# Optimization experiments

Hardware: AMD Instinct MI355X
Metric: run time of the kernel (lower is better)

Reference implementation:

```python
"""Hybrid decoder layer with parallel head groups (Hymba-style integration).

One layer = pre-RMSNorm -> single combined input projection whose columns are
partitioned between two head groups that read the same normalised input:
  group A: LFM2/Hymba-style short gated convolution, y = B * conv3(C * u),
           depthwise causal width-3 conv over positions (16 channel groups x 64)
  group B: sliding-window (128) grouped-query attention, 16 query heads /
           2 kv heads, head_dim 64, learned per-head attention sinks
           (gpt-oss style), ALiBi distance penalty, computed in banded
           128-query blocks (each block sees itself and the previous block).
Each group is widened Mamba-block style: its slice of the input projection also
produces a SiLU gate of the group's width, applied after a per-group RMSNorm.
Group outputs are concatenated over head groups -> one output projection ->
residual add. A final RMSNorm closes the trunk.

Inputs:
  x              (BATCH, SEQ, D_MODEL)
  norm_in        (DEPTH, D_MODEL)
  w_in           (DEPTH, D_MODEL, D_IN_PROJ)
  conv_w         (DEPTH, CONV_WIDTH, D_CONV)
  attn_sinks     (DEPTH, N_Q_HEADS)
  norm_conv_out  (DEPTH, D_CONV)
  norm_attn_out  (DEPTH, D_ATTN)
  w_out          (DEPTH, D_MIX, D_MODEL)
  norm_final     (D_MODEL,)
Output: (BATCH, SEQ, D_MODEL)
"""
import jax, jax.numpy as jnp
from jax import lax

D_MODEL = 1024
BATCH = 8
SEQ = 2048
DEPTH = 1

CONV_GROUPS = 16
CONV_GROUP_DIM = 64
D_CONV = CONV_GROUPS * CONV_GROUP_DIM
CONV_WIDTH = 3
N_Q_HEADS = 16
N_KV_HEADS = 2
HEAD_DIM = 64
Q_PER_KV = N_Q_HEADS // N_KV_HEADS
D_ATTN = N_Q_HEADS * HEAD_DIM
D_KV = N_KV_HEADS * HEAD_DIM
WINDOW = 128
BLOCK = 128
D_MIX = D_CONV + D_ATTN
D_IN_PROJ = 4 * D_CONV + 2 * D_ATTN + 2 * D_KV
SPLIT_POINTS = (D_CONV, 2 * D_CONV, 3 * D_CONV, 4 * D_CONV,
                4 * D_CONV + D_ATTN,
                4 * D_CONV + D_ATTN + D_KV,
                4 * D_CONV + D_ATTN + 2 * D_KV)
RMS_EPS = 1e-5


def rms_norm(x, gain):
    xf = x.astype(jnp.float32)
    y = xf * lax.rsqrt(jnp.mean(xf * xf, axis=-1, keepdims=True) + RMS_EPS)
    return (y * gain.astype(jnp.float32)).astype(x.dtype)


def alibi_slopes(n_heads):
    return jnp.exp2(-8.0 * jnp.arange(1, n_heads + 1, dtype=jnp.float32) / n_heads)


def short_conv(u, w):
    k = w[:, None, :].astype(u.dtype)
    return lax.conv_general_dilated(
        u, k, window_strides=(1,), padding=[(CONV_WIDTH - 1, 0)],
        dimension_numbers=("NWC", "WIO", "NWC"), feature_group_count=u.shape[-1])


def sliding_window_attention(q, k, v, sinks):
    bsz, seq, _ = q.shape
    nb = seq // BLOCK
    q = q.reshape(bsz, nb, BLOCK, N_KV_HEADS, Q_PER_KV, HEAD_DIM)
    k = k.reshape(bsz, nb, BLOCK, N_KV_HEADS, HEAD_DIM)
    v = v.reshape(bsz, nb, BLOCK, N_KV_HEADS, HEAD_DIM)
    pad = ((0, 0), (1, 0), (0, 0), (0, 0), (0, 0))
    k_band = jnp.concatenate([jnp.pad(k, pad)[:, :-1], k], axis=2)
    v_band = jnp.concatenate([jnp.pad(v, pad)[:, :-1], v], axis=2)
    scores = jnp.einsum("bnqhgd,bnkhd->bnhgqk", q, k_band).astype(jnp.float32)
    scores = scores * (HEAD_DIM ** -0.5)
    qi = jnp.arange(BLOCK)
    kj = jnp.arange(2 * BLOCK)
    dist = BLOCK + qi[:, None] - kj[None, :]
    key_pos = jnp.arange(nb)[:, None] * BLOCK - BLOCK + kj[None, :]
    valid = ((dist >= 0) & (dist < WINDOW))[None, :, :] & (key_pos >= 0)[:, None, :]
    slopes = alibi_slopes(N_Q_HEADS).reshape(N_KV_HEADS, Q_PER_KV)
    alibi = -slopes[:, :, None, None] * dist.astype(jnp.float32)
    scores = jnp.where(valid[None, :, None, None], scores + alibi[None, None], -jnp.inf)
    sink = sinks.astype(jnp.float32).reshape(N_KV_HEADS, Q_PER_KV)[None, None, :, :, None, None]
    m = jnp.maximum(jnp.max(scores, axis=-1, keepdims=True), sink)
    p = jnp.exp(scores - m)
    denom = jnp.sum(p, axis=-1, keepdims=True) + jnp.exp(sink - m)
    probs = (p / denom).astype(v.dtype)
    out = jnp.einsum("bnhgqk,bnkhd->bnqhgd", probs, v_band)
    return out.reshape(bsz, seq, D_ATTN)


def setup_inputs(seed: int = 0) -> dict:
    key = jax.random.key(seed)
    ks = jax.random.split(key, 10)
    f32 = jnp.float32
    x = jax.random.normal(ks[0], (BATCH, SEQ, D_MODEL), f32)
    norm_in = 1.0 + 0.1 * jax.random.normal(ks[1], (DEPTH, D_MODEL), f32)
    w_in = jax.random.normal(ks[2], (DEPTH, D_MODEL, D_IN_PROJ), f32) * D_MODEL ** -0.5
    conv_w = jax.random.normal(ks[3], (DEPTH, CONV_WIDTH, D_CONV), f32) * CONV_WIDTH ** -0.5
    attn_sinks = jax.random.normal(ks[4], (DEPTH, N_Q_HEADS), f32)
    norm_conv_out = 1.0 + 0.1 * jax.random.normal(ks[5], (DEPTH, D_CONV), f32)
    norm_attn_out = 1.0 + 0.1 * jax.random.normal(ks[6], (DEPTH, D_ATTN), f32)
    w_out = jax.random.normal(ks[7], (DEPTH, D_MIX, D_MODEL), f32) * D_MIX ** -0.5
    norm_final = 1.0 + 0.1 * jax.random.normal(ks[8], (D_MODEL,), f32)
    return {"x": x, "norm_in": norm_in, "w_in": w_in, "conv_w": conv_w,
            "attn_sinks": attn_sinks, "norm_conv_out": norm_conv_out,
            "norm_attn_out": norm_attn_out, "w_out": w_out, "norm_final": norm_final}


def reference(x, norm_in, w_in, conv_w, attn_sinks, norm_conv_out, norm_attn_out, w_out, norm_final):
    for layer in range(DEPTH):
        h = rms_norm(x, norm_in[layer])
        proj = jnp.einsum("bsd,de->bse", h, w_in[layer])
        cb, cc, cu, gate_c, q, k, v, gate_a = jnp.split(proj, SPLIT_POINTS, axis=-1)
        conv_y = cb * short_conv(cc * cu, conv_w[layer])
        conv_y = rms_norm(conv_y, norm_conv_out[layer]) * jax.nn.silu(gate_c)
        attn_y = sliding_window_attention(q, k, v, attn_sinks[layer])
        attn_y = rms_norm(attn_y, norm_attn_out[layer]) * jax.nn.silu(gate_a)
        mixed = jnp.concatenate([conv_y, attn_y], axis=-1)
        x = x + jnp.einsum("bse,ed->bsd", mixed, w_out[layer])
    return rms_norm(x, norm_final)
```

## Files before the change

### kernel.hip

```cpp
#include <hip/hip_runtime.h>
#include <hip/hip_cooperative_groups.h>
#include <cstdio>
#include <cstdint>
namespace cg = cooperative_groups;

#define LAS __attribute__((address_space(3)))
#define XB_TMO      128
#define XB_XCNT(j)  (256  + 64 * (j))
#define XB_XSUB(j)  (1280 + 64 * (j))
#define XB_XGEN(j)  (2304 + 64 * (j))
#define XB_TOP      3328
#define XB_TOPGEN   3392
#define XCD_BAR_WORDS 3456
#define XB_SPIN_CAP (1u << 18)

__device__ __forceinline__ unsigned xb_ld(unsigned* p)              { return __hip_atomic_load(p, __ATOMIC_RELAXED, __HIP_MEMORY_SCOPE_AGENT); }
__device__ __forceinline__ unsigned xb_add(unsigned* p, unsigned v) { return __hip_atomic_fetch_add(p, v, __ATOMIC_RELAXED, __HIP_MEMORY_SCOPE_AGENT); }
__device__ __forceinline__ unsigned xb_xcc_id() { return (unsigned)__builtin_amdgcn_s_getreg((3 << 11) | 20) & 0xFu; }
#define XB_SPIN(cond, bar) do { unsigned _sp = 0; while (cond) { __builtin_amdgcn_s_sleep(1); \
    if ((++_sp & 255u) == 0u) { if (xb_ld(&(bar)[XB_TMO])) break; if (_sp > XB_SPIN_CAP) { atomicAdd(&(bar)[XB_TMO], 1u); break; } } } } while (0)

struct XcdBarrier {
    unsigned* bar; unsigned x; unsigned total;
    volatile LAS unsigned* st;
};

__device__ __forceinline__ XcdBarrier xcd_barrier_post(unsigned* bar, volatile LAS unsigned* st, unsigned total) {
    XcdBarrier b; b.bar = bar; b.x = xb_xcc_id(); b.st = st; b.total = total;
    if (threadIdx.x == 0) (void)xb_add(&bar[XB_XCNT(b.x)], 1u);
    return b;
}
__device__ __forceinline__ void xcd_barrier_complete(unsigned* bar, unsigned x, unsigned& nloc, unsigned& nx, unsigned G) {
    unsigned sum, cnt, mine, sp = 0u;
    for (;;) {
        sum = 0u; cnt = 0u; mine = 0u;
#pragma unroll
        for (unsigned j = 0; j < 16; ++j) { const unsigned c = xb_ld(&bar[XB_XCNT(j)]); sum += c; cnt += (c > 0u) ? 1u : 0u; mine = (j == x) ? c : mine; }
        if (sum == G) break;
        __builtin_amdgcn_s_sleep(1);
        if ((++sp & 255u) == 0u) { if (xb_ld(&bar[XB_TMO])) break; if (sp > XB_SPIN_CAP) { atomicAdd(&bar[XB_TMO], 1u); break; } }
    }
    nloc = mine > 0u ? mine : 1u; nx = cnt > 0u ? cnt : 1u;
}

__device__ __forceinline__ void xcd_barrier(const XcdBarrier& b) {
    asm volatile("s_waitcnt vmcnt(0)" ::: "memory");
    __syncthreads();
    if (threadIdx.x == 0) {
        unsigned* bar = b.bar;
        __builtin_amdgcn_s_waitcnt(0);
        unsigned nloc = b.st[0], nx = b.st[1];
        if (nloc == 0u) { xcd_barrier_complete(bar, b.x, nloc, nx, b.total); b.st[0] = nloc; b.st[1] = nx; }
        const unsigned old = xb_add(&bar[XB_XSUB(b.x)], 1u);
        const unsigned gen = old / nloc;
        if (old + 1u == (gen + 1u) * nloc) {
            __builtin_amdgcn_fence(__ATOMIC_RELEASE, "agent");
            asm volatile("s_waitcnt vmcnt(0)" ::: "memory");
            const unsigned og = xb_add(&bar[XB_TOP], 1u);
            const unsigned tg = og / nx;
            if (og + 1u == (tg + 1u) * nx) xb_add(&bar[XB_TOPGEN], 1u);
            else XB_SPIN(xb_ld(&bar[XB_TOPGEN]) == tg, bar);
            __builtin_amdgcn_fence(__ATOMIC_ACQUIRE, "agent");
            xb_add(&bar[XB_XGEN(b.x)], 1u);
            asm volatile("s_waitcnt vmcnt(0)" ::: "memory");
        } else {
            XB_SPIN(xb_ld(&bar[XB_XGEN(b.x)]) == gen, bar);
            __builtin_amdgcn_fence(__ATOMIC_ACQUIRE, "agent");
            asm volatile("s_waitcnt vmcnt(0)" ::: "memory");
        }
    }
    __syncthreads();
}

typedef unsigned wt_u32x4 __attribute__((ext_vector_type(4)));
typedef float wt_f32x4 __attribute__((ext_vector_type(4)));
__device__ __forceinline__ void st_wt16(void* p, wt_u32x4 v) { asm volatile("global_store_dwordx4 %0, %1, off sc1\n\ts_nop 1" :: "v"(p), "v"(v) : "memory"); }
__device__ __forceinline__ void st_wt16f(void* p, wt_f32x4 v) { asm volatile("global_store_dwordx4 %0, %1, off sc1\n\ts_nop 1" :: "v"(p), "v"(v) : "memory"); }
namespace pg8 {
#define PG8_LAS __attribute__((address_space(3)))
typedef unsigned short bf16_t;
typedef short bf16x8 __attribute__((ext_vector_type(8)));
typedef float f32x4 __attribute__((ext_vector_type(4)));
typedef unsigned u32x4 __attribute__((ext_vector_type(4)));
constexpr int BM = 256, BK = 64, HALF = 128, HTB = HALF * BK * 2  , STAGE_BYTES = 8 * HTB, NXCD = 8, WGM = 8;

__host__ __device__ __forceinline__ int lds_byte(int r, int c) { const int st = (r >> 4) * 2 + (c >> 5), rr = r & 15, cc = c & 31, ob = rr * 64 + cc * 2; return st * 1024 + (ob ^ (((ob >> 9) & 1) << 5)); }
__host__ __device__ __forceinline__ void stage_rc(int b, int& R, int& C) { const int st = b / 1024, sb = b % 1024, swz = sb ^ (((sb >> 9) & 1) << 5); R = (st >> 1) * 16 + swz / 64; C = (st & 1) * 32 + (swz % 64) / 2; }
__host__ __device__ __forceinline__ int perm32(int rho) { const int n = rho >> 4, i = rho & 15; return 8 * (i >> 2) + 4 * n + (i & 3); }

struct Unit { int pm, pn; };
struct Gemm { const bf16_t* A; const bf16_t* Bt; int M, N, K; };

struct StaticOrder {
    int nM, nN, nwg, G, c, base, lim;
    __host__ __device__ void init(int M, int N, int G_, int c_) { nM = M / BM; nN = N / BM; nwg = nM * nN; G = G_; c = c_; base = 0; lim = nwg; }
    __host__ __device__ void window(int b, int l) { base = b; lim = l; }
    __host__ __device__ bool next(int i, Unit& u) const {
        const long L = (long)base + (long)i * G + c; if (L >= lim) return false;
        int wgid = (int)L; { const int q = nwg / NXCD, r = nwg % NXCD, xcd = wgid % NXCD, off = wgid / NXCD; wgid = (xcd < r ? xcd * (q + 1) : r * (q + 1) + (xcd - r) * q) + off; }
        const int nig = WGM * nN, gid = wgid / nig, fm = gid * WGM, gsz = (nM - fm) < WGM ? (nM - fm) : WGM;
        u.pm = fm + ((wgid % nig) % gsz); u.pn = (wgid % nig) / gsz; return true;
    }
    __device__ __forceinline__ void a_ready(const Unit&) const {}
    __device__ __forceinline__ void done(const Unit&) const {}
};

struct ArriveOrder : StaticOrder {
    unsigned* cnt; int first_pn;
    __device__ __forceinline__ void done(const Unit& u) const {
        if (cnt != nullptr && u.pn == first_pn) {
            asm volatile("s_waitcnt vmcnt(0)" ::: "memory");
            if ((threadIdx.x & 63) == 0) __hip_atomic_fetch_add(cnt, 1u, __ATOMIC_RELAXED, __HIP_MEMORY_SCOPE_AGENT);
        }
    }
};

__device__ __forceinline__ unsigned cvt_pk_bf16(float lo, float hi) { unsigned r; asm volatile("v_cvt_pk_bf16_f32 %0, %1, %2" : "=v"(r) : "v"(lo), "v"(hi)); return r; }
typedef unsigned u32x2 __attribute__((ext_vector_type(2)));
constexpr float RMS_EPS = 1e-5f;
__device__ __forceinline__ float silu_f(float g) { return g * __builtin_amdgcn_rcpf(1.0f + __builtin_amdgcn_exp2f(-1.4426950408889634f * g)); }

struct EpiInProj {
    static constexpr bool PERM = false, AFTER_DRAIN = false, MID = false, XPF = false;
    bf16_t *MIX, *QKVG; const float *conv_w, *gain_c; float *SSCT, *HALO, *DEF;
    __device__ __forceinline__ void begin(const Unit& u, PG8_LAS unsigned char* lds) const {}
    __device__ __forceinline__ void mid(f32x4 (&acc)[2][2][4][2], const Unit& u, int wr, int fr, PG8_LAS unsigned char* lds) const {}
    __device__ __forceinline__ void operator()(f32x4 (&acc)[2][2][4][2], const Unit& u, int wr, int wc, int fr, int fq, PG8_LAS unsigned char* lds) const {
        if (u.pn >= 9) {
            const int lane = threadIdx.x & 63, j = u.pn - 9, col = j * 64 + wc * 16 + fq * 4;
            PG8_LAS f32x4* XB = (PG8_LAS f32x4*)(lds + STAGE_BYTES + 2048);
#pragma unroll
            for (int ai = 0; ai < 2; ++ai)
#pragma unroll
                for (int m = 0; m < 4; ++m) acc[ai][0][m][1] *= acc[ai][1][m][0];
            if (fr >= 14) {
// ... 113 lines not shown
struct EpiOutFused {
    static constexpr bool PERM = false, AFTER_DRAIN = true, MID = true, XPF = true;
    const float* x; float* out; const float* SSC; const float* SSA; float* SSF; const float* gF; unsigned* pcnt; unsigned* tmo;
    __device__ __forceinline__ void begin(const Unit& u, PG8_LAS unsigned char* lds) const {
        if (threadIdx.x < 256) { const int row = u.pm * BM + threadIdx.x;
            const float* pc = SSC + (size_t)u.pm * 64 * 256 + threadIdx.x;
            const f32x4 av0 = *(const f32x4*)(SSA + 8 * (size_t)row), av1 = *(const f32x4*)(SSA + 8 * (size_t)row + 4);
            float pv[64];
#pragma unroll
            for (int k = 0; k < 64; ++k) pv[k] = pc[k * 256];
            float c4[4] = {0.f, 0.f, 0.f, 0.f};
#pragma unroll
            for (int k = 0; k < 64; ++k) c4[k & 3] += pv[k];
            const float c = (c4[0] + c4[1]) + (c4[2] + c4[3]);
            const f32x4 av = av0 + av1; const float a = (av[0] + av[1]) + (av[2] + av[3]);
            ((PG8_LAS float*)(lds + STAGE_BYTES))[threadIdx.x] = __builtin_amdgcn_rsqf(c * (1.0f / 1024.0f) + RMS_EPS) * __builtin_amdgcn_sqrtf(a * (1.0f / 1024.0f) + RMS_EPS); }
    }
    __device__ __forceinline__ void mid(f32x4 (&acc)[2][2][4][2], const Unit& u, int wr, int fr, PG8_LAS unsigned char* lds) const {
        const PG8_LAS float* tab = (const PG8_LAS float*)(lds + STAGE_BYTES) + wr * 64 + fr;
#pragma unroll
        for (int ai = 0; ai < 2; ++ai)
#pragma unroll
            for (int m = 0; m < 4; ++m) {
                const float s = tab[ai * HALF + m * 16];
#pragma unroll
                for (int bj = 0; bj < 2; ++bj)
#pragma unroll
                    for (int n = 0; n < 2; ++n) acc[ai][bj][m][n] *= s;
            }
    }
    __device__ __forceinline__ void operator()(f32x4 (&acc)[2][2][4][2], const Unit& u, int wr, int wc, int fr, int fq, PG8_LAS unsigned char* lds) const {}
    __device__ __forceinline__ void fused(f32x4 (&acc)[2][2][4][2], const Unit& u, int wr, int wc, int fr, int fq, PG8_LAS unsigned char* lds, int wid, int lane) const {
        const int col0 = u.pn * BM + wc * 32 + 4 * fq;
#pragma unroll
        for (int ai = 0; ai < 2; ++ai) {
            f32x4 xv[4][2][2]; float ra[4];
#pragma unroll
            for (int m = 0; m < 4; ++m) {
                const int row = u.pm * BM + ai * HALF + wr * 64 + m * 16 + fr;
                const size_t off = (size_t)row * 1024 + col0;
                if (ai == 0 && !(wr == 1 && m == 3)) {
                    const int slot_buf = wr ? (m == 0 ? 6 : m == 1 ? 7 : 2) : (m == 0 ? 4 : m == 1 ? 5 : m == 2 ? 0 : 1);
                    const PG8_LAS unsigned char* xb = lds + slot_buf * HTB + (fr >> 1) * 1024 + (fr & 1) * 8192;
#pragma unroll
                    for (int bj = 0; bj < 2; ++bj)
#pragma unroll
                        for (int n = 0; n < 2; ++n) xv[m][bj][n] = *(const PG8_LAS f32x4*)(xb + 16 * ((wc * 8 + fq + bj * 32 + n * 4) ^ fr));
                } else {
#pragma unroll
                for (int bj = 0; bj < 2; ++bj)
#pragma unroll
                    for (int n = 0; n < 2; ++n) xv[m][bj][n] = __builtin_nontemporal_load((const f32x4*)(x + off + bj * HALF + n * 16));
                }
                { const f32x4 av = *(const f32x4*)(SSA + 8 * (size_t)row) + *(const f32x4*)(SSA + 8 * (size_t)row + 4); ra[m] = (av[0] + av[1]) + (av[2] + av[3]); }
            }
#pragma unroll
            for (int m = 0; m < 4; ++m) {
                const int row = u.pm * BM + ai * HALF + wr * 64 + m * 16 + fr;
                const float r = __builtin_amdgcn_rsqf(ra[m] * (1.0f / 1024.0f) + RMS_EPS);
                float ss = 0.f;
#pragma unroll
                for (int bj = 0; bj < 2; ++bj)
#pragma unroll
                    for (int n = 0; n < 2; ++n) {
                        const f32x4 y = xv[m][bj][n] + acc[ai][bj][m][n] * r;
                        acc[ai][bj][m][n] = y;
                        ss += (y[0] * y[0] + y[1] * y[1]) + (y[2] * y[2] + y[3] * y[3]);
                    }
                ss += __shfl_xor(ss, 16); ss += __shfl_xor(ss, 32);
                if (fq == 0) __hip_atomic_store(SSF + (size_t)row * 16 + u.pn * 4 + wc, ss, __ATOMIC_RELAXED, __HIP_MEMORY_SCOPE_AGENT);
            }
            asm volatile("" ::: "memory");
        }
        asm volatile("s_waitcnt vmcnt(0)" ::: "memory");
        __syncthreads();
        if (threadIdx.x == 0) {
            unsigned* pc = pcnt + 64 * u.pm;
            __hip_atomic_fetch_add(pc, 1u, __ATOMIC_RELAXED, __HIP_MEMORY_SCOPE_AGENT);
            unsigned sp = 0;
            while (__hip_atomic_load(pc, __ATOMIC_RELAXED, __HIP_MEMORY_SCOPE_AGENT) < 4u) {
                __builtin_amdgcn_s_sleep(1);
                if ((++sp & 255u) == 0u) { if (xb_ld(tmo)) break; if (sp > XB_SPIN_CAP) { atomicAdd(tmo, 1u); break; } }
            }
            __builtin_amdgcn_fence(__ATOMIC_ACQUIRE, "agent");
            asm volatile("s_waitcnt vmcnt(0)" ::: "memory");
        }
        __syncthreads();
        PG8_LAS float* tab = (PG8_LAS float*)(lds + STAGE_BYTES);
        if (threadIdx.x < 256) { const f32x4* p = (const f32x4*)(SSF + (size_t)(u.pm * BM + threadIdx.x) * 16);
            const f32x4 a = p[0], b = p[1], c = p[2], d = p[3];
            const float s = ((a[0] + a[1]) + (a[2] + a[3])) + ((b[0] + b[1]) + (b[2] + b[3])) + ((c[0] + c[1]) + (c[2] + c[3])) + ((d[0] + d[1]) + (d[2] + d[3]));
            tab[threadIdx.x] = __builtin_amdgcn_rsqf(s * (1.0f / 1024.0f) + RMS_EPS); }
        __syncthreads();
        f32x4 g[2][2];
#pragma unroll
        for (int bj = 0; bj < 2; ++bj)
#pragma unroll
            for (int n = 0; n < 2; ++n) g[bj][n] = *(const f32x4*)(gF + col0 + bj * HALF + n * 16);
#pragma unroll
        for (int ai = 0; ai < 2; ++ai)
#pragma unroll
            for (int m = 0; m < 4; ++m) {
                const int rl = ai * HALF + wr * 64 + m * 16 + fr;
                const float r = tab[rl];
                const size_t off = (size_t)(u.pm * BM + rl) * 1024 + col0;
#pragma unroll
                for (int bj = 0; bj < 2; ++bj)
#pragma unroll
                    for (int n = 0; n < 2; ++n) *(f32x4*)(out + off + bj * HALF + n * 16) = acc[ai][bj][m][n] * r * g[bj][n];
            }
    }
};

template <class Epi, class Sched, bool ALIGN_EPI = false, bool SP2 = false>
__device__ __forceinline__ void gemm_phase(PG8_LAS unsigned char* lds, const Gemm g, const Sched& S, const Epi& E) {
    const int tid = threadIdx.x, wid = __builtin_amdgcn_readfirstlane(tid >> 6), lane = tid & 63, wr = wid >> 2, wc = wid & 3, fr = lane & 15, fq = lane >> 4;
    const int K = g.K, nt = K / BK;
    unsigned voffA[2], voffB[2];
#pragma unroll
    for (int i = 0; i < 2; ++i) { int R, C; stage_rc(tid * 16 + i * 8192, R, C); const int Rb = Epi::PERM ? ((R & ~31) + perm32(R & 31)) : R;
        voffA[i] = (unsigned)(R * K + C) * 2u; voffB[i] = (unsigned)(Rb * K + C) * 2u; }
    unsigned voffX[2] = {0u, 0u};
    if constexpr (Epi::XPF) {
#pragma unroll
        for (int i = 0; i < 2; ++i) { const int rr = 2 * wid + i; voffX[i] = (unsigned)(rr * 1024 + 4 * (lane ^ rr)) * 4u; } }
    const size_t kstep = (size_t)(BK * 2);
    const size_t hstep = (size_t)HALF * K * 2;
    const size_t tstep = 2 * hstep;
    const unsigned ldsw = (unsigned)wid * 1024u;
    const int aoff = lds_byte(wr * 64 + fr, fq * 8), boff = lds_byte(wc * 32 + fr, fq * 8);
#define PG8_SA(b, h) (((b) * 2 + (h)) * HTB)
#define PG8_SB(b, h) ((4 + (b) * 2 + (h)) * HTB)
#define PG8_STAGE(bufoff, gbase, voff) do { _Pragma("unroll") for (int _i = 0; _i < 2; ++_i) \
        __builtin_amdgcn_global_load_lds((const unsigned*)((const char*)(gbase) + (voff)[_i]), (PG8_LAS unsigned*)(lds + (bufoff) + ldsw + _i * 8192), 16, 0, 0); } while (0)
#define PG8_LDA(dst, b, h) do { _Pragma("unroll") for (int m = 0; m < 4; ++m) _Pragma("unroll") for (int k = 0; k < 2; ++k) dst[m][k] = *(const PG8_LAS bf16x8*)(lds + PG8_SA(b, h) + aoff + m * 2048 + k * 1024); } while (0)
#define PG8_LDB(dst, b, h) do { _Pragma("unroll") for (int n = 0; n < 2; ++n) _Pragma("unroll") for (int k = 0; k < 2; ++k) dst[n][k] = *(const PG8_LAS bf16x8*)(lds + PG8_SB(b, h) + boff + n * 2048 + k * 1024); } while (0)
#define PG8_MMA(ai, bj, At, Bt) do { __builtin_amdgcn_s_setprio(1); _Pragma("unroll") for (int m = 0; m < 4; ++m) _Pragma("unroll") for (int n = 0; n < 2; ++n) _Pragma("unroll") for (int k = 0; k < 2; ++k) \
        acc[ai][bj][m][n] = __builtin_amdgcn_mfma_f32_16x16x32_bf16(Bt[n][k], At[m][k], acc[ai][bj][m][n], 0, 0, 0); __builtin_amdgcn_s_setprio(0); } while (0)
#define PG8_WAIT_V(n) asm volatile("s_waitcnt vmcnt(" #n ")" ::: "memory")
#define PG8_WAIT_L(n) asm volatile("s_waitcnt lgkmcnt(" #n ")" ::: "memory")
#define PG8_BAR __builtin_amdgcn_s_barrier()
#define PG8_SCHED __builtin_amdgcn_sched_barrier(0)
    Unit cur, nxt; int ui = 0;
    if (!S.next(0, cur)) return;
    f32x4 acc[2][2][4][2];
#pragma unroll
    for (int a = 0; a < 2; ++a)
#pragma unroll
        for (int b = 0; b < 2; ++b)
#pragma unroll
            for (int m = 0; m < 4; ++m)
#pragma unroll
                for (int n = 0; n < 2; ++n) acc[a][b][m][n] = (f32x4){0.f, 0.f, 0.f, 0.f};
    bf16x8 At[4][2], B0[2][2], B1[2][2];
    const char* cA = (const char*)g.A + (size_t)cur.pm * tstep; const char* cB = (const char*)g.Bt + (size_t)cur.pn * tstep;
    S.a_ready(cur);
    if constexpr (SP2) {
        PG8_STAGE(PG8_SB(0, 0), cB, voffB); PG8_STAGE(PG8_SB(0, 1), cB + hstep, voffB); PG8_STAGE(PG8_SA(0, 0), cA, voffA); PG8_STAGE(PG8_SA(0, 1), cA + hstep, voffA);
        E.begin(cur, lds);
        if (wr == 1) PG8_BAR;
        PG8_WAIT_V(2); PG8_BAR;
        PG8_STAGE(PG8_SB(1, 0), cB + kstep, voffB); PG8_STAGE(PG8_SA(1, 0), cA + kstep, voffA); PG8_STAGE(PG8_SB(1, 1), cB + hstep + kstep, voffB);
        PG8_WAIT_V(6); PG8_BAR;
    } else {
        PG8_STAGE(PG8_SB(0, 0), cB, voffB); PG8_STAGE(PG8_SA(0, 0), cA, voffA); PG8_STAGE(PG8_SB(0, 1), cB + hstep, voffB); PG8_STAGE(PG8_SA(0, 1), cA + hstep, voffA);
        E.begin(cur, lds);
        if (wr == 1) PG8_BAR;
        PG8_WAIT_V(4); PG8_BAR;
        PG8_STAGE(PG8_SB(1, 0), cB + kstep, voffB); PG8_STAGE(PG8_SA(1, 0), cA + kstep, voffA); PG8_STAGE(PG8_SB(1, 1), cB + hstep + kstep, voffB);
        PG8_WAIT_V(6); PG8_BAR;
    }
    for (;;) {
        const bool has_next = S.next(ui + 1, nxt);
        const char* nA = has_next ? (const char*)g.A + (size_t)nxt.pm * tstep : cA; const char* nB = has_next ? (const char*)g.Bt + (size_t)nxt.pn * tstep : cB;
// ... 51 lines not shown
        if (!has_next) break;
#pragma unroll
        for (int a = 0; a < 2; ++a)
#pragma unroll
            for (int b = 0; b < 2; ++b)
#pragma unroll
                for (int m = 0; m < 4; ++m)
#pragma unroll
                    for (int n = 0; n < 2; ++n) acc[a][b][m][n] = (f32x4){0.f, 0.f, 0.f, 0.f};
        cur = nxt; cA = nA; cB = nB; ++ui;
        E.begin(cur, lds);
        if constexpr (ALIGN_EPI) { if (wr == 1) PG8_BAR; }
    }
    PG8_WAIT_V(0);
    if constexpr (!ALIGN_EPI) { if (wr == 0) PG8_BAR; }
    PG8_BAR;
    if constexpr (Epi::AFTER_DRAIN) { E.fused(acc, cur, wr, wc, fr, fq, lds, wid, lane); S.done(cur); }
#undef PG8_SA
#undef PG8_SB
#undef PG8_STAGE
#undef PG8_LDA
#undef PG8_LDB
#undef PG8_MMA
#undef PG8_WAIT_V
#undef PG8_WAIT_L
#undef PG8_BAR
#undef PG8_SCHED
}
}
constexpr int M = 16384, DM = 1024, NPROJ = 6400, DMIX = 2048, SEQ = 2048;
constexpr int QP = 2304;
constexpr size_t MiB = 1u << 20;
constexpr size_t WS_SSA = 9 * MiB, WS_SSF = 512 * 1024;
constexpr size_t WS_WOUT = 2 * MiB;
constexpr size_t WS_HALO = 6 * MiB;
constexpr size_t WS_DEF = 7 * MiB;
constexpr size_t WS_WIN = 10 * MiB;
constexpr size_t WS_XN = 24 * MiB;
constexpr size_t WS_MIX = 56 * MiB;
constexpr size_t WS_QKVG = 120 * MiB;
constexpr size_t WS_SSC = 192 * MiB;
constexpr size_t WS_END = 196 * MiB;
constexpr int NWAVES = 8;
constexpr int LDS_BYTES = 147456;
typedef unsigned short bf16;
typedef unsigned v4u __attribute__((ext_vector_type(4)));
typedef unsigned v2u __attribute__((ext_vector_type(2)));
typedef float f32x4 __attribute__((ext_vector_type(4)));
typedef float f32x16 __attribute__((ext_vector_type(16)));
typedef short bf16x8 __attribute__((ext_vector_type(8)));
typedef short s16x4 __attribute__((ext_vector_type(4)));
#define LDS_WAIT() asm volatile("s_waitcnt lgkmcnt(0)" ::: "memory")
__device__ __forceinline__ unsigned pk2(float lo, float hi) { return pg8::cvt_pk_bf16(lo, hi); }
__device__ __forceinline__ float bflo(unsigned w) { return __uint_as_float(w << 16); }
__device__ __forceinline__ float bfhi(unsigned w) { return __uint_as_float(w & 0xffff0000u); }
__device__ __forceinline__ float wave_sum(float v) {
#pragma unroll
    for (int o = 1; o < 64; o <<= 1) v += __shfl_xor(v, o);
    return v;
}
__device__ __forceinline__ float silu(float g) { return g * __builtin_amdgcn_rcpf(1.0f + __builtin_amdgcn_exp2f(-1.4426950408889634f * g)); }

__device__ __forceinline__ int win_dst_row(int n) {
    if (n < 4096) { const int s = n >> 10, jc = n & 1023, j = jc >> 6, ch = jc & 63, wc = ch >> 4, fq = (ch >> 2) & 3, i = ch & 3, bj = s >> 1, nn = s & 1;
        return 2304 + 256 * j + 128 * bj + 32 * wc + 16 * nn + 4 * fq + i; }
    const int a = n - 4096, pn = a >> 8, lg = a & 255, bj = lg >> 7, wc = (lg >> 5) & 3, fq = (lg >> 3) & 3, nn = (lg >> 2) & 1, i = lg & 3;
    return 256 * pn + 128 * bj + 32 * wc + 16 * nn + 4 * fq + i;
}
template <bool PERMUTE>
__device__ __forceinline__ void p0_transpose_item(const float* W, int K, int N, bf16* WT, LAS float* scr, int item, int lane) {
    const int nblk = N / 32, kb = item / nblk, nb = item % nblk, k0 = 64 * kb, n0 = 32 * nb;
    float wv[32];
#pragma unroll
    for (int i = 0; i < 32; ++i) wv[i] = __builtin_nontemporal_load(W + (size_t)(k0 + 2 * i + (lane >> 5)) * N + n0 + (lane & 31));
#pragma unroll
    for (int i = 0; i < 32; ++i) scr[(2 * i + (lane >> 5)) * 33 + (lane & 31)] = wv[i];
    LDS_WAIT(); asm volatile("" ::: "memory");
    const int c = lane & 7;
#pragma unroll
    for (int j = 0; j < 4; ++j) { const int n = (lane >> 3) + 8 * j; const LAS float* s = scr + (8 * c) * 33 + n;
        v4u o; o.x = pk2(s[0 * 33], s[1 * 33]); o.y = pk2(s[2 * 33], s[3 * 33]); o.z = pk2(s[4 * 33], s[5 * 33]); o.w = pk2(s[6 * 33], s[7 * 33]);
        const int dr = PERMUTE ? win_dst_row(n0 + n) : (n0 + n);
        if (PERMUTE && n0 < 4096) __builtin_nontemporal_store(o, (v4u*)(WT + (size_t)dr * K + k0 + 8 * c));
        else if (!PERMUTE) st_wt16(WT + (size_t)dr * K + k0 + 8 * c, o);
        else *(v4u*)(WT + (size_t)dr * K + k0 + 8 * c) = o; }
    LDS_WAIT(); asm volatile("" ::: "memory");
}
__device__ __forceinline__ void rms_row_to_bf16(const float* xrow, const float* g, bf16* orow, int lane) {
    const f32x4* xr = (const f32x4*)xrow + lane; const f32x4* gr = (const f32x4*)g + lane;
    f32x4 v[4]; float s = 0.f;
#pragma unroll
    for (int j = 0; j < 4; ++j) { v[j] = xr[64 * j]; s += (v[j].x * v[j].x + v[j].y * v[j].y) + (v[j].z * v[j].z + v[j].w * v[j].w); }
    const float rstd = __builtin_amdgcn_rsqf(wave_sum(s) * (1.f / DM) + pg8::RMS_EPS);
    unsigned long long* o8 = (unsigned long long*)orow + lane;
#pragma unroll
    for (int j = 0; j < 4; ++j) { const f32x4 gg = gr[64 * j]; const f32x4 y = v[j] * rstd * gg;
        o8[64 * j] = (unsigned long long)pk2(y.x, y.y) | ((unsigned long long)pk2(y.z, y.w) << 32); }
}

__device__ __forceinline__ void rms_rows4_to_bf16(const float* xrow, const float* g, bf16* orow, int lane) {
    f32x4 v[4][4]; float s[4];
#pragma unroll
    for (int r = 0; r < 4; ++r) { const f32x4* xr = (const f32x4*)(xrow + (size_t)r * DM) + lane;
#pragma unroll
        for (int j = 0; j < 4; ++j) v[r][j] = __builtin_nontemporal_load(xr + 64 * j); }
#pragma unroll
    for (int r = 0; r < 4; ++r) { float t = 0.f;
#pragma unroll
        for (int j = 0; j < 4; ++j) t += (v[r][j].x * v[r][j].x + v[r][j].y * v[r][j].y) + (v[r][j].z * v[r][j].z + v[r][j].w * v[r][j].w);
        s[r] = t; }
#pragma unroll
    for (int o = 1; o < 64; o <<= 1) {
#pragma unroll
        for (int r = 0; r < 4; ++r) s[r] += __shfl_xor(s[r], o); }
    const f32x4* gr = (const f32x4*)g + lane;
#pragma unroll
    for (int r = 0; r < 4; ++r) { const float rstd = __builtin_amdgcn_rsqf(s[r] * (1.f / DM) + pg8::RMS_EPS);
        unsigned long long* o8 = (unsigned long long*)(orow + (size_t)r * DM) + lane;
#pragma unroll
        for (int j = 0; j < 4; ++j) { const f32x4 y = v[r][j] * rstd * gr[64 * j];
            o8[64 * j] = (unsigned long long)pk2(y.x, y.y) | ((unsigned long long)pk2(y.z, y.w) << 32); } }
}

constexpr int KP = 72, VP = 264;
constexpr int LDS_KS = 0, LDS_VT = 256 * KP * 2, LDS_SS = LDS_VT + 64 * VP * 2, LDS_WT = LDS_SS + 4096 + 2048;
__device__ __forceinline__ void attn_unit(LAS unsigned char* lds, int unit, int mode, const bf16* QKVG, const float* sinks, const float* gain_a, bf16* MIX, float* SSA) {
    const int tid = threadIdx.x, lane = tid & 63, w = __builtin_amdgcn_readfirstlane(tid >> 6);
    const int kvh = unit & 1, blk = unit >> 1, nblk = blk & 15, T0 = blk * 128;
    const int hl = (mode == 0) ? w : (mode <= 2) ? (4 * (mode - 1) + (w & 3)) : (2 * (mode - 3) + (w & 1));
    const int i0 = (mode == 0) ? 0 : (mode <= 2) ? 2 * (w >> 2) : (w >> 1), i1 = (mode == 0) ? 4 : (mode <= 2) ? i0 + 2 : i0 + 1;
    LAS bf16* Ks = (LAS bf16*)(lds + LDS_KS); LAS bf16* Vt = (LAS bf16*)(lds + LDS_VT); LAS float* SS = (LAS float*)(lds + LDS_SS);
    const int h = kvh * 8 + hl, q = lane & 31, hh = lane >> 5;
    SS[tid] = 0.f; SS[tid + 512] = 0.f;
    const int r8 = lane >> 3, c8 = lane & 7;
    const bf16* qrow0 = QKVG + (size_t)(T0 + r8) * QP + h * 64 + 8 * c8;
    const bf16* grow0 = qrow0 + 1280;
    LAS bf16* WT = (LAS bf16*)(lds + LDS_WT) + w * (32 * KP);
    LAS bf16* wt_row = WT + r8 * KP + 8 * c8;
    LAS bf16* wt_frq = WT + q * KP + 8 * hh;
    LAS bf16* wt_frd = WT + q * KP + 4 * hh;
    bf16x8 qr[4]; v2u gt[8]; v4u qrow[4], grow[4];
#pragma unroll
    for (int k = 0; k < 4; ++k) qrow[k] = __builtin_nontemporal_load((const v4u*)(qrow0 + (size_t)(32 * i0 + 8 * k) * QP));
    {
        const int rp = tid >> 2, qd = tid & 3, row = 2 * rp;
        const bool valid = (nblk > 0) || (row >= 128);
        const int tok = valid ? (T0 - 128 + row) : T0;
        const bf16* src = QKVG + (size_t)tok * QP + 1024 + kvh * 64 + qd * 16;
        v4u k0[2], k1[2], v0[2], v1[2];
#pragma unroll
        for (int c = 0; c < 2; ++c) { k0[c] = *(const v4u*)(src + 8 * c); k1[c] = *(const v4u*)(src + QP + 8 * c); v0[c] = *(const v4u*)(src + 128 + 8 * c); v1[c] = *(const v4u*)(src + QP + 128 + 8 * c);
            if (!valid) { k0[c] = k1[c] = v0[c] = v1[c] = (v4u){0u, 0u, 0u, 0u}; } }
#pragma unroll
        for (int c = 0; c < 2; ++c) { *(LAS v4u*)(Ks + row * KP + qd * 16 + 8 * c) = k0[c]; *(LAS v4u*)(Ks + (row + 1) * KP + qd * 16 + 8 * c) = k1[c]; }
        const int kq = row & 15, pos = (row & ~15) + (kq & 3) + 4 * ((kq >> 3) & 1) + 8 * ((kq >> 2) & 1);
#pragma unroll
        for (int c = 0; c < 2; ++c)
#pragma unroll
            for (int e = 0; e < 4; ++e) { const unsigned a = v0[c][e], b = v1[c][e];
                *(LAS unsigned*)(Vt + (qd * 16 + 8 * c + 2 * e) * VP + pos) = (a & 0xffffu) | (b << 16);
                *(LAS unsigned*)(Vt + (qd * 16 + 8 * c + 2 * e + 1) * VP + pos) = (a >> 16) | (b & 0xffff0000u); }
    }
    __syncthreads();
    constexpr float LOG2E = 1.4426950408889634f;
    const float slope2 = exp2f(-0.5f * (float)(h + 1)) * LOG2E, sink2 = sinks[h] * LOG2E;
    LAS float* GN = SS + 8 * 128 + w * 64;
    GN[lane] = gain_a[h * 64 + lane];
// ... 80 lines not shown
            ss += (o0 * o0 + o1 * o1) + (o2 * o2 + o3 * o3);
            const f32x4 gn = *(const LAS f32x4*)(GN + 4 * hh + 32 * db + 8 * g4);
            v2u z; z.x = pk2(o0 * gn[0] * silu(bflo(gt[e].x)), o1 * gn[1] * silu(bfhi(gt[e].x)));
            z.y = pk2(o2 * gn[2] * silu(bflo(gt[e].y)), o3 * gn[3] * silu(bfhi(gt[e].y)));
            *(LAS v2u*)(wt_frd + 32 * db + 8 * g4) = z;
        }
        {
            bf16* orow0 = MIX + (size_t)(T0 + 32 * i + r8) * DMIX + 1024 + h * 64 + 8 * c8;
#pragma unroll
            for (int k = 0; k < 4; ++k) { const v4u v = *(const LAS v4u*)(wt_row + 8 * k * KP); *(v4u*)(orow0 + (size_t)(8 * k) * DMIX) = v; }
        }
#pragma unroll
        for (int k = 0; k < 4; ++k) *(LAS v4u*)(wt_row + 8 * k * KP) = qrow[k];
        ss += __shfl_xor(ss, 32);
        if (hh == 0) SS[w * 128 + 32 * i + q] = ss;
#pragma unroll
        for (int s = 0; s < 4; ++s) qr[s] = *(const LAS bf16x8*)(wt_frq + 16 * s);
    }
    __syncthreads();
    if (tid < 128) { float s = 0.f;
#pragma unroll
        for (int ww = 0; ww < 8; ++ww) s += SS[ww * 128 + tid];
        float* sa = SSA + (size_t)(T0 + tid) * 8 + kvh * 4;
        if (mode == 0) *(f32x4*)sa = (f32x4){s, 0.f, 0.f, 0.f};
        else if (mode <= 2) { sa[2 * (mode - 1)] = s; sa[2 * (mode - 1) + 1] = 0.f; }
        else sa[mode - 3] = s; }
    __syncthreads();
}

__device__ __forceinline__ void conv_fixup(int idx, int lane, const float* DEF, const float* HALO, const float* conv_w, const float* gain_c, bf16* MIX, float* SSC) {
    const int pm = idx >> 1, rho = idx & 1;
    if ((pm & 7) == 0) return;
    const int c = lane * 16, t = pm * 256 + rho;
    const float* d = DEF + ((size_t)(pm * 2 + rho) * 3) * 1024 + c;
    const float* p1 = rho ? (DEF + ((size_t)(pm * 2) * 3 + 1) * 1024 + c) : (HALO + ((size_t)(pm - 1) * 2 + 1) * 1024 + c);
    const float* p2 = rho ? (HALO + ((size_t)(pm - 1) * 2 + 1) * 1024 + c) : (HALO + ((size_t)(pm - 1) * 2) * 1024 + c);
    float ss = 0.f; unsigned zw[8];
#pragma unroll
    for (int e4 = 0; e4 < 4; ++e4) {
        const f32x4 cb = *(const f32x4*)(d + 4 * e4), u0 = *(const f32x4*)(d + 1024 + 4 * e4), g = *(const f32x4*)(d + 2048 + 4 * e4), u1 = *(const f32x4*)(p1 + 4 * e4), u2 = *(const f32x4*)(p2 + 4 * e4);
        const f32x4 w0 = *(const f32x4*)(conv_w + c + 4 * e4), w1 = *(const f32x4*)(conv_w + 1024 + c + 4 * e4), w2 = *(const f32x4*)(conv_w + 2048 + c + 4 * e4), gn = *(const f32x4*)(gain_c + c + 4 * e4);
        const f32x4 raw = cb * (w0 * u2 + w1 * u1 + w2 * u0);
        ss += (raw[0] * raw[0] + raw[1] * raw[1]) + (raw[2] * raw[2] + raw[3] * raw[3]);
        zw[2 * e4] = pk2(raw[0] * gn[0] * silu(g[0]), raw[1] * gn[1] * silu(g[1])); zw[2 * e4 + 1] = pk2(raw[2] * gn[2] * silu(g[2]), raw[3] * gn[3] * silu(g[3]));
    }
    *(v4u*)(MIX + (size_t)t * DMIX + c) = (v4u){zw[0], zw[1], zw[2], zw[3]}; *(v4u*)(MIX + (size_t)t * DMIX + c + 8) = (v4u){zw[4], zw[5], zw[6], zw[7]};
    ss = wave_sum(ss); if (lane == 0) SSC[(size_t)pm * 64 * 256 + rho] = ss;
}

__device__ __forceinline__ void group_arrive(unsigned* cnt) {
    asm volatile("s_waitcnt vmcnt(0)" ::: "memory");
    __syncthreads();
    if (threadIdx.x == 0) __hip_atomic_fetch_add(cnt, 1u, __ATOMIC_RELAXED, __HIP_MEMORY_SCOPE_AGENT);
}
__device__ __forceinline__ void group_wait(unsigned* cnt, unsigned want, unsigned* bar) {
    if (threadIdx.x == 0) {
        unsigned sp = 0;
        while (__hip_atomic_load(cnt, __ATOMIC_RELAXED, __HIP_MEMORY_SCOPE_AGENT) < want) {
            __builtin_amdgcn_s_sleep(2);
            if ((++sp & 255u) == 0u) { if (xb_ld(&bar[XB_TMO])) break; if (sp > XB_SPIN_CAP) { atomicAdd(&bar[XB_TMO], 1u); break; } }
        }
        __builtin_amdgcn_fence(__ATOMIC_ACQUIRE, "agent");
        asm volatile("s_waitcnt vmcnt(0)" ::: "memory");
    }
    __syncthreads();
}

constexpr size_t WS_BAR = 1536 * 1024;
constexpr int LDS_TAB = 131072, LDS_MISC = LDS_TAB + 1024;
struct Args { const float *x, *norm_in, *w_in, *conv_w, *sinks, *norm_conv, *norm_attn, *w_out, *norm_final; float* out; unsigned char* ws; int use_cg; int pad; };
__global__ void __launch_bounds__(NWAVES * 64, 2) fwd_megakernel(Args a) {
    extern __shared__ __attribute__((aligned(16))) unsigned char lds_raw[];
    LAS unsigned char* lds = (LAS unsigned char*)lds_raw;
    const int tid = threadIdx.x, lane = tid & 63, wave = __builtin_amdgcn_readfirstlane(tid >> 6);
    const int G = gridDim.x, gw = blockIdx.x * NWAVES + wave, NGW = G * NWAVES;
    unsigned char* ws = a.ws;
    float* SSC = (float*)(ws + WS_SSC); float* SSA = (float*)(ws + WS_SSA); float* SSF = (float*)(ws + WS_SSF);
    bf16* WOUT = (bf16*)(ws + WS_WOUT); bf16* WIN = (bf16*)(ws + WS_WIN); bf16* XN = (bf16*)(ws + WS_XN); bf16* MIX = (bf16*)(ws + WS_MIX);
    bf16* QKVG = (bf16*)(ws + WS_QKVG); float* HALO = (float*)(ws + WS_HALO); float* DEF = (float*)(ws + WS_DEF);
    if (a.use_cg) cg::this_grid().sync();
    volatile LAS unsigned* MISC = (volatile LAS unsigned*)(lds + LDS_MISC);
    if (tid < 32) MISC[tid] = 0u;
    __syncthreads();
    const XcdBarrier bar = xcd_barrier_post((unsigned*)(ws + WS_BAR), MISC + 8, gridDim.x);
    const XcdBarrier gbar = xcd_barrier_post((unsigned*)(ws + WS_BAR + 65536) + (blockIdx.x & 7) * 4096, MISC + 10, 32u);
    unsigned* gwo = (unsigned*)(ws + WS_BAR) + 3520;

    {
        LAS float* scr = (LAS float*)(lds + wave * 16384);
        constexpr int I_IN = (DM / 64) * (NPROJ / 32);
        if (G == 256) {
            { const int kb = gw >> 7, nb = gw & 127; p0_transpose_item<true>(a.w_in, DM, NPROJ, WIN, scr, kb * (NPROJ / 32) + nb, lane); }
            if (gw < 1152) { const int kb = gw / 72, nb = 128 + gw % 72; p0_transpose_item<true>(a.w_in, DM, NPROJ, WIN, scr, kb * (NPROJ / 32) + nb, lane); }
        } else
        for (int it = gw; it < I_IN; it += NGW) p0_transpose_item<true>(a.w_in, DM, NPROJ, WIN, scr, it, lane);
        for (int m = gw * 4; m < M; m += NGW * 4) rms_rows4_to_bf16(a.x + (size_t)m * DM, a.norm_in, XN + (size_t)m * DM, lane);
    }
    xcd_barrier(bar);
    {
        pg8::Gemm g{XN, WIN, M, NPROJ, DM}; pg8::ArriveOrder S; S.init(M, NPROJ, G, (int)blockIdx.x);
        pg8::EpiInProj E{MIX, QKVG, a.conv_w, a.norm_conv, SSC, HALO, DEF};
        const bool flow = (G == 256);
        unsigned* gca = (unsigned*)(ws + WS_BAR) + 4096 + 64 * (blockIdx.x & 7);
        unsigned* gcc = (unsigned*)(ws + WS_BAR) + 8192 + 64 * (blockIdx.x & 7);
        S.cnt = flow ? gca : nullptr; S.first_pn = (blockIdx.x < 64) ? 12 : 8 + (int)(blockIdx.x >> 6);
        pg8::gemm_phase<pg8::EpiInProj, pg8::ArriveOrder, true, true>(lds, g, S, E);
        if (flow) {
            group_arrive(gcc);
            const int gb = blockIdx.x & 7, l = blockIdx.x >> 3;
            if (l >= 8) {
                group_wait(gca, 256u, (unsigned*)(ws + WS_BAR));
                attn_unit(lds, gb * 32 + l, 0, QKVG, a.sinks, a.norm_attn, MIX, SSA);
                {
                    LAS float* scr = (LAS float*)(lds + wave * 16384);
                    constexpr int I_OUT = (DMIX / 64) * (DM / 32);
                    const int it = ((blockIdx.x & 7) * 24 + (l - 8)) * NWAVES + wave;
                    if (it < I_OUT) p0_transpose_item<false>(a.w_out, DMIX, DM, WOUT, scr, it, lane);
                    asm volatile("s_waitcnt vmcnt(0)" ::: "memory");
                    __syncthreads();
                    if (tid == 0) __hip_atomic_fetch_add(gwo, 1u, __ATOMIC_RELAXED, __HIP_MEMORY_SCOPE_AGENT);
                }
            } else group_wait(gca, 256u, (unsigned*)(ws + WS_BAR));
            attn_unit(lds, gb * 32 + (l >> 2), 3 + (l & 3), QKVG, a.sinks, a.norm_attn, MIX, SSA);
            if (l >= 24) {
                group_wait(gcc, 32u, (unsigned*)(ws + WS_BAR));
                if (l != 24 && wave < 2) conv_fixup(2 * (gb * 8 + (l - 24)) + wave, lane, DEF, HALO, a.conv_w, a.norm_conv, MIX, SSC);
            }
        } else {
            xcd_barrier(bar);
            for (int unit = blockIdx.x; unit < 256; unit += G) attn_unit(lds, unit, 0, QKVG, a.sinks, a.norm_attn, MIX, SSA);
            for (int idx = gw; idx < 128; idx += NGW) conv_fixup(idx, lane, DEF, HALO, a.conv_w, a.norm_conv, MIX, SSC);
            LAS float* scr = (LAS float*)(lds + wave * 16384);
            constexpr int I_OUT = (DMIX / 64) * (DM / 32);
            for (int it = gw; it < I_OUT; it += NGW) p0_transpose_item<false>(a.w_out, DMIX, DM, WOUT, scr, it, lane);
        }
    }
    if (G == 256) { xcd_barrier(gbar); group_wait(gwo, 192u, (unsigned*)(ws + WS_BAR)); }
    else xcd_barrier(bar);
    if (G == 256) {
        pg8::Gemm g{MIX, WOUT, M, DM, DMIX}; pg8::StaticOrder S; S.init(M, DM, G, (int)blockIdx.x);
        pg8::EpiOutFused E{a.x, a.out, SSC, SSA, SSF, a.norm_final, (unsigned*)(ws + WS_BAR) + 12288, (unsigned*)(ws + WS_BAR) + XB_TMO};
        pg8::gemm_phase<pg8::EpiOutFused, pg8::StaticOrder, false, true>(lds, g, S, E);
    } else {
        {
            pg8::Gemm g{MIX, WOUT, M, DM, DMIX}; pg8::StaticOrder S; S.init(M, DM, G, (int)blockIdx.x);
            pg8::EpiOut E{a.x, a.out, SSC, SSA, SSF};
            pg8::gemm_phase<pg8::EpiOut, pg8::StaticOrder, true, true>(lds, g, S, E);
        }
        xcd_barrier(bar);
        for (int m = gw; m < M; m += NGW) {
            float s = SSF[(size_t)m * 16 + (lane & 15)];
            s += __shfl_xor(s, 1); s += __shfl_xor(s, 2); s += __shfl_xor(s, 4); s += __shfl_xor(s, 8);
            const float rstd = __builtin_amdgcn_rsqf(s * (1.f / DM) + pg8::RMS_EPS);
            f32x4* o = (f32x4*)(a.out + (size_t)m * DM) + lane; const f32x4* gf = (const f32x4*)a.norm_final + lane;
#pragma unroll
            for (int j = 0; j < 4; ++j) o[64 * j] = o[64 * j] * rstd * gf[64 * j];
        }
    }
}

extern "C" void kernel_launch(void* const* d_in, const int* in_sizes, int n_in, void* d_out, int out_size, void* d_ws, size_t ws_size, hipStream_t stream) {
    static int grid = 0;
    if (grid == 0) {
        if (n_in != 9 || in_sizes[0] != M * DM || out_size != M * DM || ws_size < WS_END) { fprintf(stderr, "kernel_launch: unexpected shapes (n_in %d in0 %d out %d ws %zu)\n", n_in, n_in > 0 ? in_sizes[0] : -1, out_size, ws_size); grid = -1; return; }
        int dev = 0, cus = 0, per_cu = 0;
        (void)hipGetDevice(&dev); (void)hipDeviceGetAttribute(&cus, hipDeviceAttributeMultiprocessorCount, dev);
        if (hipFuncSetAttribute((const void*)fwd_megakernel, hipFuncAttributeMaxDynamicSharedMemorySize, LDS_BYTES) != hipSuccess) { fprintf(stderr, "kernel_launch: hipFuncSetAttribute failed\n"); grid = -1; return; }
        if (hipOccupancyMaxActiveBlocksPerMultiprocessor(&per_cu, (const void*)fwd_megakernel, NWAVES * 64, LDS_BYTES) != hipSuccess || per_cu < 1) { fprintf(stderr, "kernel_launch: occupancy query says %d\n", per_cu); per_cu = 1; }
        (void)hipGetLastError();
        grid = cus * 1;
    }
    if (grid < 0) return;
    (void)hipMemsetAsync((unsigned char*)d_ws + WS_BAR, 0, 65536 + 8 * 16384, stream);
    Args a{};
    a.x = (const float*)d_in[0]; a.norm_in = (const float*)d_in[1]; a.w_in = (const float*)d_in[2]; a.conv_w = (const float*)d_in[3]; a.sinks = (const float*)d_in[4];
    a.norm_conv = (const float*)d_in[5]; a.norm_attn = (const float*)d_in[6]; a.w_out = (const float*)d_in[7]; a.norm_final = (const float*)d_in[8];
    a.out = (float*)d_out; a.ws = (unsigned char*)d_ws; a.use_cg = 0; a.pad = 0;
    void* args[] = {&a};
    hipError_t e = hipLaunchCooperativeKernel((const void*)fwd_megakernel, dim3(grid), dim3(NWAVES * 64), args, LDS_BYTES, stream);
    if (e != hipSuccess) fprintf(stderr, "cooperative launch failed: %s (grid %d)\n", hipGetErrorString(e), grid);
}
```

Baseline: 340.2 us.

## Replace per-group barrier and w_out counter with single global XCD barrier

Removes the separate per-group barrier (gbar) and the w_out-transpose completion counter (gwo) that gated the output GEMM, and uses the single global XCD barrier instead. It also drops the acquire fence after the row-partial spin wait, reading the sum-of-squares partials with relaxed atomic 64-bit loads. The non-permuted transpose store now uses a plain vector store instead of st_wt16, and the workspace memset shrinks. The aim is fewer sync points and less setup work. The risk is weaker memory ordering and a coarser barrier, which may make some blocks wait longer.

New measurement: 337.7 us. No clear change (-0.7%).

```diff
diff --git a/kernel.hip b/kernel.hip
--- a/kernel.hip
+++ b/kernel.hip
@@ -21,16 +21,17 @@
     if ((++_sp & 255u) == 0u) { if (xb_ld(&(bar)[XB_TMO])) break; if (_sp > XB_SPIN_CAP) { atomicAdd(&(bar)[XB_TMO], 1u); break; } } } } while (0)
 
 struct XcdBarrier {
-    unsigned* bar; unsigned x; unsigned total;
+    unsigned* bar; unsigned x;
     volatile LAS unsigned* st;
 };
 
-__device__ __forceinline__ XcdBarrier xcd_barrier_post(unsigned* bar, volatile LAS unsigned* st, unsigned total) {
-    XcdBarrier b; b.bar = bar; b.x = xb_xcc_id(); b.st = st; b.total = total;
+__device__ __forceinline__ XcdBarrier xcd_barrier_post(unsigned* bar, volatile LAS unsigned* st) {
+    XcdBarrier b; b.bar = bar; b.x = xb_xcc_id(); b.st = st;
     if (threadIdx.x == 0) (void)xb_add(&bar[XB_XCNT(b.x)], 1u);
     return b;
 }
-__device__ __forceinline__ void xcd_barrier_complete(unsigned* bar, unsigned x, unsigned& nloc, unsigned& nx, unsigned G) {
+__device__ __forceinline__ void xcd_barrier_complete(unsigned* bar, unsigned x, unsigned& nloc, unsigned& nx) {
+    const unsigned G = gridDim.x * gridDim.y * gridDim.z;
     unsigned sum, cnt, mine, sp = 0u;
     for (;;) {
         sum = 0u; cnt = 0u; mine = 0u;
@@ -50,7 +51,7 @@
         unsigned* bar = b.bar;
         __builtin_amdgcn_s_waitcnt(0);
         unsigned nloc = b.st[0], nx = b.st[1];
-        if (nloc == 0u) { xcd_barrier_complete(bar, b.x, nloc, nx, b.total); b.st[0] = nloc; b.st[1] = nx; }
+        if (nloc == 0u) { xcd_barrier_complete(bar, b.x, nloc, nx); b.st[0] = nloc; b.st[1] = nx; }
         const unsigned old = xb_add(&bar[XB_XSUB(b.x)], 1u);
         const unsigned gen = old / nloc;
         if (old + 1u == (gen + 1u) * nloc) {
@@ -330,14 +331,16 @@
                 __builtin_amdgcn_s_sleep(1);
                 if ((++sp & 255u) == 0u) { if (xb_ld(tmo)) break; if (sp > XB_SPIN_CAP) { atomicAdd(tmo, 1u); break; } }
             }
-            __builtin_amdgcn_fence(__ATOMIC_ACQUIRE, "agent");
-            asm volatile("s_waitcnt vmcnt(0)" ::: "memory");
         }
         __syncthreads();
         PG8_LAS float* tab = (PG8_LAS float*)(lds + STAGE_BYTES);
-        if (threadIdx.x < 256) { const f32x4* p = (const f32x4*)(SSF + (size_t)(u.pm * BM + threadIdx.x) * 16);
-            const f32x4 a = p[0], b = p[1], c = p[2], d = p[3];
-            const float s = ((a[0] + a[1]) + (a[2] + a[3])) + ((b[0] + b[1]) + (b[2] + b[3])) + ((c[0] + c[1]) + (c[2] + c[3])) + ((d[0] + d[1]) + (d[2] + d[3]));
+        if (threadIdx.x < 256) { const unsigned long long* p8 = (const unsigned long long*)(SSF + (size_t)(u.pm * BM + threadIdx.x) * 16);
+            unsigned long long w8[8];
+#pragma unroll
+            for (int k = 0; k < 8; ++k) w8[k] = __hip_atomic_load(p8 + k, __ATOMIC_RELAXED, __HIP_MEMORY_SCOPE_AGENT);
+            float s = 0.f;
+#pragma unroll
+            for (int k = 0; k < 8; ++k) s += __uint_as_float((unsigned)w8[k]) + __uint_as_float((unsigned)(w8[k] >> 32));
             tab[threadIdx.x] = __builtin_amdgcn_rsqf(s * (1.0f / 1024.0f) + RMS_EPS); }
         __syncthreads();
         f32x4 g[2][2];
@@ -555,7 +558,6 @@
         v4u o; o.x = pk2(s[0 * 33], s[1 * 33]); o.y = pk2(s[2 * 33], s[3 * 33]); o.z = pk2(s[4 * 33], s[5 * 33]); o.w = pk2(s[6 * 33], s[7 * 33]);
         const int dr = PERMUTE ? win_dst_row(n0 + n) : (n0 + n);
         if (PERMUTE && n0 < 4096) __builtin_nontemporal_store(o, (v4u*)(WT + (size_t)dr * K + k0 + 8 * c));
-        else if (!PERMUTE) st_wt16(WT + (size_t)dr * K + k0 + 8 * c, o);
         else *(v4u*)(WT + (size_t)dr * K + k0 + 8 * c) = o; }
     LDS_WAIT(); asm volatile("" ::: "memory");
 }
@@ -802,9 +804,7 @@
     volatile LAS unsigned* MISC = (volatile LAS unsigned*)(lds + LDS_MISC);
     if (tid < 32) MISC[tid] = 0u;
     __syncthreads();
-    const XcdBarrier bar = xcd_barrier_post((unsigned*)(ws + WS_BAR), MISC + 8, gridDim.x);
-    const XcdBarrier gbar = xcd_barrier_post((unsigned*)(ws + WS_BAR + 65536) + (blockIdx.x & 7) * 4096, MISC + 10, 32u);
-    unsigned* gwo = (unsigned*)(ws + WS_BAR) + 3520;
+    const XcdBarrier bar = xcd_barrier_post((unsigned*)(ws + WS_BAR), MISC + 8);
 
     {
         LAS float* scr = (LAS float*)(lds + wave * 16384);
@@ -836,9 +836,7 @@
                     constexpr int I_OUT = (DMIX / 64) * (DM / 32);
                     const int it = ((blockIdx.x & 7) * 24 + (l - 8)) * NWAVES + wave;
                     if (it < I_OUT) p0_transpose_item<false>(a.w_out, DMIX, DM, WOUT, scr, it, lane);
-                    asm volatile("s_waitcnt vmcnt(0)" ::: "memory");
                     __syncthreads();
-                    if (tid == 0) __hip_atomic_fetch_add(gwo, 1u, __ATOMIC_RELAXED, __HIP_MEMORY_SCOPE_AGENT);
                 }
             } else group_wait(gca, 256u, (unsigned*)(ws + WS_BAR));
             attn_unit(lds, gb * 32 + (l >> 2), 3 + (l & 3), QKVG, a.sinks, a.norm_attn, MIX, SSA);
@@ -855,8 +853,7 @@
             for (int it = gw; it < I_OUT; it += NGW) p0_transpose_item<false>(a.w_out, DMIX, DM, WOUT, scr, it, lane);
         }
     }
-    if (G == 256) { xcd_barrier(gbar); group_wait(gwo, 192u, (unsigned*)(ws + WS_BAR)); }
-    else xcd_barrier(bar);
+    xcd_barrier(bar);
     if (G == 256) {
         pg8::Gemm g{MIX, WOUT, M, DM, DMIX}; pg8::StaticOrder S; S.init(M, DM, G, (int)blockIdx.x);
         pg8::EpiOutFused E{a.x, a.out, SSC, SSA, SSF, a.norm_final, (unsigned*)(ws + WS_BAR) + 12288, (unsigned*)(ws + WS_BAR) + XB_TMO};
@@ -891,7 +888,7 @@
         grid = cus * 1;
     }
     if (grid < 0) return;
-    (void)hipMemsetAsync((unsigned char*)d_ws + WS_BAR, 0, 65536 + 8 * 16384, stream);
+    (void)hipMemsetAsync((unsigned char*)d_ws + WS_BAR, 0, 65536, stream);
     Args a{};
     a.x = (const float*)d_in[0]; a.norm_in = (const float*)d_in[1]; a.w_in = (const float*)d_in[2]; a.conv_w = (const float*)d_in[3]; a.sinks = (const float*)d_in[4];
     a.norm_conv = (const float*)d_in[5]; a.norm_attn = (const float*)d_in[6]; a.w_out = (const float*)d_in[7]; a.norm_final = (const float*)d_in[8];
```
